# Performance work log

Hardware: AMD Instinct MI355X
Metric: run time of the kernel (lower is better)

Reference implementation:

```python
import jax, jax.numpy as jnp
from jax import lax

D_MODEL = 1024
BATCH = 16
SEQ = 2048
DEPTH = 2
DEC_BATCH = 2
DEC_SEQ = 8192

GRID_W = 64
HEAD_DIM = 64
ATT_HEADS = 8
ATT_KV_HEADS = 2
ATT_GROUPS = ATT_HEADS // ATT_KV_HEADS
Q_BLOCK = 128
ROPE_THETA = 10000.0
GLA_HEADS = 4
GLA_DK = 64
GLA_DV = 128
GLA_GATE_RANK = 16
GLA_GATE_TAU = 16.0
GLA_CHUNK = 64
RET_HEADS = 4
RET_DK = 64
RET_DV = 128
RET_CHUNK = 128
BRANCH_W = 512
N_BRANCH = 3
D_FF = 4 * D_MODEL
EPS = 1e-6

IN_SPLITS = (ATT_HEADS * HEAD_DIM, ATT_KV_HEADS * HEAD_DIM, ATT_KV_HEADS * HEAD_DIM,
             GLA_HEADS * GLA_DK, GLA_HEADS * GLA_DK, GLA_HEADS * GLA_DV, 2 * GLA_GATE_RANK, GLA_HEADS * GLA_DV,
             RET_HEADS * RET_DK, RET_HEADS * RET_DK, RET_HEADS * RET_DV, RET_HEADS * RET_DV)
IN_WIDTH = sum(IN_SPLITS)


def rms_norm(x, g):
    xf = x.astype(jnp.float32)
    y = xf * lax.rsqrt(jnp.mean(xf * xf, axis=-1, keepdims=True) + EPS)
    return (y * g.astype(jnp.float32)).astype(x.dtype)


def head_group_norm(x):
    xf = x.astype(jnp.float32)
    mu = jnp.mean(xf, axis=-1, keepdims=True)
    xc = xf - mu
    return xc * lax.rsqrt(jnp.mean(xc * xc, axis=-1, keepdims=True) + EPS)


def split_columns(p):
    out, start = [], 0
    for w in IN_SPLITS:
        out.append(p[..., start:start + w])
        start += w
    return out


def axial_rope_tables(seq_len):
    rows = seq_len // GRID_W
    row_ids = jnp.repeat(jnp.arange(rows), GRID_W).astype(jnp.float32)
    col_ids = jnp.tile(jnp.arange(GRID_W), rows).astype(jnp.float32)
    axis_dim = HEAD_DIM // 2
    inv = ROPE_THETA ** (-jnp.arange(0, axis_dim, 2, dtype=jnp.float32) / axis_dim)
    ang_r = row_ids[:, None] * inv[None, :]
    ang_c = col_ids[:, None] * inv[None, :]
    ang_r = jnp.concatenate([ang_r, ang_r], axis=-1)
    ang_c = jnp.concatenate([ang_c, ang_c], axis=-1)
    return (jnp.cos(ang_r), jnp.sin(ang_r), jnp.cos(ang_c), jnp.sin(ang_c))


def _rotate(x, cos, sin):
    x1, x2 = jnp.split(x, 2, axis=-1)
    rot = jnp.concatenate([-x2, x1], axis=-1)
    return x * cos[:, None, :] + rot * sin[:, None, :]


def apply_axial_rope(x, rope):
    cos_r, sin_r, cos_c, sin_c = rope
    xr, xc = jnp.split(x, 2, axis=-1)
    return jnp.concatenate([_rotate(xr, cos_r, sin_r), _rotate(xc, cos_c, sin_c)], axis=-1).astype(x.dtype)


def gqa_attention(q, k, v):
    B, S = q.shape[0], q.shape[1]
    nb = S // Q_BLOCK
    qb = q.reshape(B, nb, Q_BLOCK, ATT_KV_HEADS, ATT_GROUPS, HEAD_DIM).transpose(1, 0, 2, 3, 4, 5)
    scale = HEAD_DIM ** -0.5

    def block(qi):
        s = jnp.einsum('bqhgd,bkhd->bhgqk', qi, k, preferred_element_type=jnp.float32) * scale
        p = jax.nn.softmax(s, axis=-1)
        return jnp.einsum('bhgqk,bkhd->bqhgd', p.astype(v.dtype), v)

    o = lax.map(block, qb)
    return o.transpose(1, 0, 2, 3, 4, 5).reshape(B, S, ATT_HEADS * HEAD_DIM)


def gla_scan(q, k, v, log_a):
    B, H, S, dk = q.shape
    dv = v.shape[-1]
    C = GLA_CHUNK
    n = S // C
    chunk = lambda t: t.reshape(B, H, n, C, t.shape[-1]).transpose(2, 0, 1, 3, 4)
    causal = jnp.tril(jnp.ones((C, C), dtype=bool))
    mid = C // 2 - 1

    def step(state, inp):
        qi, ki, vi, ai = inp
        qf, kf, vf = qi.astype(jnp.float32), ki.astype(jnp.float32), vi.astype(jnp.float32)
        b = jnp.cumsum(ai, axis=-2)
        b_ref = b[..., mid:mid + 1, :]
        q_in = qf * jnp.exp(b - b_ref)
        k_in = kf * jnp.exp(b_ref - b)
        s = jnp.where(causal, jnp.einsum('bhid,bhjd->bhij', q_in, k_in), 0.0)
        intra = jnp.einsum('bhij,bhjv->bhiv', s, vf)
        inter = jnp.einsum('bhid,bhdv->bhiv', qf * jnp.exp(b), state)
        b_last = b[..., -1:, :]
        new = state * jnp.exp(b_last[..., 0, :])[..., :, None] + jnp.einsum(
            'bhjd,bhjv->bhdv', kf * jnp.exp(b_last - b), vf)
        return new, intra + inter

    state0 = jnp.zeros((B, H, dk, dv), jnp.float32)
    _, o = lax.scan(step, state0, (chunk(q), chunk(k), chunk(v), chunk(log_a)))
    return o.transpose(1, 2, 0, 3, 4).reshape(B, H, S, dv)


def retention_scan(q, k, v, log_gamma):
    B, H, S, dk = q.shape
    dv = v.shape[-1]
    C = RET_CHUNK
    n = S // C
    chunk = lambda t: t.reshape(B, H, n, C, t.shape[-1]).transpose(2, 0, 1, 3, 4)
    idx = jnp.arange(C, dtype=jnp.float32)
    diff = idx[:, None] - idx[None, :]
    lg = log_gamma[:, None, None]
    decay_mask = jnp.where(diff >= 0, jnp.exp(lg * jnp.maximum(diff, 0.0)), 0.0)
    q_decay = jnp.exp(log_gamma[:, None] * (idx + 1.0))[:, :, None]
    k_decay = jnp.exp(log_gamma[:, None] * (C - 1.0 - idx))[:, :, None]
    chunk_decay = jnp.exp(log_gamma * C)[:, None, None]

    def step(state, inp):
        qi, ki, vi = inp
        qf, kf, vf = qi.astype(jnp.float32), ki.astype(jnp.float32), vi.astype(jnp.float32)
        s = jnp.einsum('bhid,bhjd->bhij', qf, kf) * decay_mask
        intra = jnp.einsum('bhij,bhjv->bhiv', s, vf)
        inter = jnp.einsum('bhid,bhdv->bhiv', qf, state) * q_decay
        new = state * chunk_decay + jnp.einsum('bhjd,bhjv->bhdv', kf * k_decay, vf)
        return new, intra + inter

    state0 = jnp.zeros((B, H, dk, dv), jnp.float32)
    _, o = lax.scan(step, state0, (chunk(q), chunk(k), chunk(v)))
    return o.transpose(1, 2, 0, 3, 4).reshape(B, H, S, dv)


def _flip(t):
    return jnp.flip(t, axis=2)


def mixer(xn, w_in, q_gain, k_gain, gla_w_gate, gla_b_gate, gla_gain, w_branch, w_merge, w_out, rope):
    B, S, D = xn.shape
    f32 = jnp.float32
    aq, ak, av, gq, gk, gv, ga, gg, rq, rk, rv, rg = split_columns(xn @ w_in)
    to_heads = lambda t, h: t.reshape(B, S, h, -1).transpose(0, 2, 1, 3)

    q = apply_axial_rope(rms_norm(aq.reshape(B, S, ATT_HEADS, HEAD_DIM), q_gain), rope)
    k = apply_axial_rope(rms_norm(ak.reshape(B, S, ATT_KV_HEADS, HEAD_DIM), k_gain), rope)
    v = av.reshape(B, S, ATT_KV_HEADS, HEAD_DIM)
    o_att = gqa_attention(q, k, v)

    gq_h = to_heads(gq, GLA_HEADS) * (GLA_DK ** -0.5)
    gk_h = to_heads(gk, GLA_HEADS)
    gv_h = to_heads(gv, GLA_HEADS)
    z = ga.astype(f32)
    la_f = jax.nn.log_sigmoid(z[..., :GLA_GATE_RANK] @ gla_w_gate[0].astype(f32)
                              + gla_b_gate[0].astype(f32)) / GLA_GATE_TAU
    la_b = jax.nn.log_sigmoid(z[..., GLA_GATE_RANK:] @ gla_w_gate[1].astype(f32)
                              + gla_b_gate[1].astype(f32)) / GLA_GATE_TAU
    la_f, la_b = to_heads(la_f, GLA_HEADS), to_heads(la_b, GLA_HEADS)
    o_g = gla_scan(gq_h, gk_h, gv_h, la_f) + _flip(
        gla_scan(_flip(gq_h), _flip(gk_h), _flip(gv_h), _flip(la_b)))
    o_g = rms_norm(o_g, gla_gain).transpose(0, 2, 1, 3).reshape(B, S, GLA_HEADS * GLA_DV)
    o_gla = (o_g * jax.nn.silu(gg.astype(f32))).astype(xn.dtype)

    rq_h = to_heads(apply_axial_rope(rq.reshape(B, S, RET_HEADS, RET_DK), rope), RET_HEADS)
    rk_h = to_heads(apply_axial_rope(rk.reshape(B, S, RET_HEADS, RET_DK), rope), RET_HEADS) * (RET_DK ** -0.5)
    rv_h = to_heads(rv, RET_HEADS)
    lg_f = jnp.log(1.0 - 2.0 ** (-5.0 - jnp.arange(RET_HEADS, dtype=f32)))
    lg_b = lg_f[::-1]
    o_r = retention_scan(rq_h, rk_h, rv_h, lg_f) + _flip(
        retention_scan(_flip(rq_h), _flip(rk_h), _flip(rv_h), lg_b))
    o_r = head_group_norm(o_r).transpose(0, 2, 1, 3).reshape(B, S, RET_HEADS * RET_DV)
    o_ret = (o_r * jax.nn.silu(rg.astype(f32))).astype(xn.dtype)

    gates = jax.nn.sigmoid((xn @ w_merge).astype(f32)).reshape(B, S, N_BRANCH, D)
    branches = (o_att, o_gla, o_ret)
    merged = gates[:, :, 0] * (branches[0] @ w_branch[0]).astype(f32)
    for i in range(1, N_BRANCH):
        merged = merged + gates[:, :, i] * (branches[i] @ w_branch[i]).astype(f32)
    return merged.astype(xn.dtype) @ w_out


def squared_relu_mlp(x, w_up, w_down):
    h = jax.nn.relu(x @ w_up)
    return (h * h) @ w_down


def trunk(x, norm_mix, norm_mlp, w_in, attn_q_norm, attn_k_norm, gla_w_gate, gla_b_gate,
          gla_out_norm, w_branch, w_merge, w_out, w_up, w_down, norm_final):
    rope = axial_rope_tables(x.shape[1])
    for l in range(DEPTH):
        h = x + mixer(rms_norm(x, norm_mix[l]), w_in[l], attn_q_norm[l], attn_k_norm[l],
                      gla_w_gate[l], gla_b_gate[l], gla_out_norm[l], w_branch[l], w_merge[l], w_out[l], rope)
        x = h + squared_relu_mlp(rms_norm(h, norm_mlp[l]), w_up[l], w_down[l])
    return rms_norm(x, norm_final)


def setup_inputs(seed: int = 0) -> dict:
    key = jax.random.key(seed)
    ks = jax.random.split(key, 20)
    f32 = jnp.float32
    nrm = lambda k, shape, scale: jax.random.normal(k, shape, f32) * scale
    gain = lambda k, shape: 1.0 + 0.02 * jax.random.normal(k, shape, f32)
    return {
        "x_prompt": jax.random.normal(ks[0], (BATCH, SEQ, D_MODEL), f32),
        "x_sample": jax.random.normal(ks[1], (DEC_BATCH, DEC_SEQ, D_MODEL), f32),
        "norm_mix": gain(ks[2], (DEPTH, D_MODEL)),
        "norm_mlp": gain(ks[3], (DEPTH, D_MODEL)),
        "w_in": nrm(ks[4], (DEPTH, D_MODEL, IN_WIDTH), D_MODEL ** -0.5),
        "attn_q_norm": gain(ks[5], (DEPTH, HEAD_DIM)),
        "attn_k_norm": gain(ks[6], (DEPTH, HEAD_DIM)),
        "gla_w_gate": nrm(ks[7], (DEPTH, 2, GLA_GATE_RANK, GLA_HEADS * GLA_DK), GLA_GATE_RANK ** -0.5),
        "gla_b_gate": nrm(ks[8], (DEPTH, 2, GLA_HEADS * GLA_DK), 0.1),
        "gla_out_norm": gain(ks[9], (DEPTH, GLA_DV)),
        "w_branch": nrm(ks[10], (DEPTH, N_BRANCH, BRANCH_W, D_MODEL), BRANCH_W ** -0.5),
        "w_merge": nrm(ks[11], (DEPTH, D_MODEL, N_BRANCH * D_MODEL), D_MODEL ** -0.5),
        "w_out": nrm(ks[12], (DEPTH, D_MODEL, D_MODEL), D_MODEL ** -0.5),
        "w_up": nrm(ks[13], (DEPTH, D_MODEL, D_FF), D_MODEL ** -0.5),
        "w_down": nrm(ks[14], (DEPTH, D_FF, D_MODEL), D_FF ** -0.5),
        "norm_final": gain(ks[15], (D_MODEL,)),
    }


def reference(x_prompt, x_sample, norm_mix, norm_mlp, w_in, attn_q_norm, attn_k_norm, gla_w_gate,
              gla_b_gate, gla_out_norm, w_branch, w_merge, w_out, w_up, w_down, norm_final):
    y_prompt = trunk(x_prompt, norm_mix, norm_mlp, w_in, attn_q_norm, attn_k_norm, gla_w_gate, gla_b_gate,
                     gla_out_norm, w_branch, w_merge, w_out, w_up, w_down, norm_final)
    y_sample = trunk(x_sample, norm_mix, norm_mlp, w_in, attn_q_norm, attn_k_norm, gla_w_gate, gla_b_gate,
                     gla_out_norm, w_branch, w_merge, w_out, w_up, w_down, norm_final)
    return (y_prompt, y_sample)
```

## Files before the change

kernel.hip:

```cpp
#include <hip/hip_runtime.h>
#include <hip/hip_cooperative_groups.h>
#include <cstdio>
#include <cstdint>
namespace cg = cooperative_groups;
namespace pg8 {
#define PG8_LAS __attribute__((address_space(3)))
typedef unsigned short bf16_t;
typedef short bf16x8 __attribute__((ext_vector_type(8)));
typedef float f32x4 __attribute__((ext_vector_type(4)));
typedef unsigned u32x4 __attribute__((ext_vector_type(4)));
constexpr int BM = 256, BK = 64, HALF = 128, HTB = HALF * BK * 2  , STAGE_BYTES = 8 * HTB, NXCD = 8, WGM = 8;

__host__ __device__ __forceinline__ int lds_byte(int r, int c) { const int st = (r >> 4) * 2 + (c >> 5), rr = r & 15, cc = c & 31, ob = rr * 64 + cc * 2; return st * 1024 + (ob ^ (((ob >> 9) & 1) << 5)); }
__host__ __device__ __forceinline__ void stage_rc(int b, int& R, int& C) { const int st = b / 1024, sb = b % 1024, swz = sb ^ (((sb >> 9) & 1) << 5); R = (st >> 1) * 16 + swz / 64; C = (st & 1) * 32 + (swz % 64) / 2; }
__host__ __device__ __forceinline__ int perm32(int rho) { const int n = rho >> 4, i = rho & 15; return 8 * (i >> 2) + 4 * n + (i & 3); }

struct Unit { int pm, pn; };
struct Gemm { const bf16_t* A; const bf16_t* Bt; int M, N, K; int a_grp; size_t a_grp_bytes; };

struct StaticOrder {
    int nM, nN, nwg, G, c;
    __host__ __device__ void init(int M, int N, int G_, int c_) { nM = M / BM; nN = N / BM; nwg = nM * nN; G = G_; c = c_; }
    __host__ __device__ bool next(int i, Unit& u) const {
        const long L = (long)i * G + c; if (L >= nwg) return false;
// ... 391 lines not shown
  if(hi==0)wsf[32+r32]=l_reg;asm volatile("s_waitcnt lgkmcnt(0)":::"memory");
  float rli[16];
  #pragma unroll
  for(int r=0;r<16;++r)rli[r]=__builtin_amdgcn_rcpf(wsf[32+crow(r,hi)]);
  bf16*Ow=Ou+(long)(wid*QBLK)*PO;
  { bf16*stg=(bf16*)(shm+LDS_OST)+wid*2048;
    #pragma unroll
    for(int r=0;r<16;++r){const int orow=crow(r,hi);
      #pragma unroll
      for(int d0=0;d0<2;++d0)stg[orow*64+d0*32+r32]=__float2bfloat16(o[d0][r]*rli[r]);}
    asm volatile("s_waitcnt lgkmcnt(0)":::"memory");
    #pragma unroll
    for(int i=0;i<4;++i){const int row=i*8+(lane>>3),ch=lane&7; const u32x4 v=*(const u32x4*)(stg+row*64+ch*8); ATTN_STORE16(Ow+(long)row*PO+ch*8,v);} }
  asm volatile("s_waitcnt lgkmcnt(0)\n\ts_barrier":::"memory");
  #undef DMA_K
  #undef DMA_V
  #undef CMASK
  #undef START
  #undef RESC
  #undef ROT
}
constexpr int ATTN_LDS_BYTES=LDS_BYTES;
#undef SBAR
#undef WAIT_BAR
}
#define GAS __attribute__((address_space(1)))
#define LAS __attribute__((address_space(3)))
typedef unsigned short bf16;
typedef unsigned v4u __attribute__((ext_vector_type(4)));
typedef unsigned v2u __attribute__((ext_vector_type(2)));
typedef float f32x4 __attribute__((ext_vector_type(4)));
typedef short bf16x8 __attribute__((ext_vector_type(8)));
#define LDS_WAIT() asm volatile("s_waitcnt lgkmcnt(0)" ::: "memory")

constexpr int NWAVES = 8;
constexpr int DM = 1024, FF = 4096, DEPTH = 2;
constexpr int MH = 24576, MP = 16384;
constexpr int SP = 2048, SS = 8192;
constexpr int PW = 4096, INW = 3872;
constexpr int C_AQ = 0, C_AK = 512, C_AV = 640, C_GQ = 768, C_GK = 1024, C_GV = 1280, C_GA = 1792, C_GG = 1824, C_RQ = 2336, C_RK = 2592, C_RV = 2848, C_RG = 3360;
constexpr float EPS = 1e-6f;
constexpr float ATT_C2 = 0.125f * 1.4426950408889634f;

constexpr size_t MiB = 1u << 20;
constexpr size_t WS_CTL = 0, CTL_ZERO_BYTES = 65536;
constexpr int CW_BAR = 4096;
constexpr size_t WS_W = 1 * MiB, LW = 35 * MiB;
constexpr size_t OW_IN = 0, OW_MERGE = 8 * MiB, OW_BR = 14 * MiB, OW_OUT = 17 * MiB, OW_UP = 19 * MiB, OW_DOWN = 27 * MiB;
constexpr size_t WS_XN = 71 * MiB;
constexpr size_t WS_PROJ = 119 * MiB;
constexpr size_t WS_MERGED = WS_PROJ + 144 * MiB;
constexpr size_t WS_OBUF = 311 * MiB;
constexpr size_t OB1 = (size_t)MH * 512;
constexpr size_t WS_END = 431 * MiB;

constexpr int RING_BYTES = 131072, MISC_OFF = RING_BYTES + 320, LDS_BYTES = 147456;

__device__ __forceinline__ unsigned f2bf(float f) { unsigned u = __builtin_bit_cast(unsigned, f); return (u + 0x7fffu + ((u >> 16) & 1u)) >> 16; }
__device__ __forceinline__ unsigned pk2(float lo, float hi) { return f2bf(lo) | (f2bf(hi) << 16); }
__device__ __forceinline__ float bf_lo(unsigned w) { return __builtin_bit_cast(float, w << 16); }
__device__ __forceinline__ float bf_hi(unsigned w) { return __builtin_bit_cast(float, w & 0xffff0000u); }
__device__ __forceinline__ float bf1(unsigned short h) { return __builtin_bit_cast(float, (unsigned)h << 16); }
__device__ __forceinline__ void unpack8(const v4u w, float (&v)[8]) { v[0] = bf_lo(w.x); v[1] = bf_hi(w.x); v[2] = bf_lo(w.y); v[3] = bf_hi(w.y); v[4] = bf_lo(w.z); v[5] = bf_hi(w.z); v[6] = bf_lo(w.w); v[7] = bf_hi(w.w); }
__device__ __forceinline__ v4u pack8(const float (&v)[8]) { v4u w; w.x = pk2(v[0], v[1]); w.y = pk2(v[2], v[3]); w.z = pk2(v[4], v[5]); w.w = pk2(v[6], v[7]); return w; }
__device__ __forceinline__ float wave_sum(float v) {
#pragma unroll
    for (int o = 1; o < 64; o <<= 1) v += __shfl_xor(v, o);
    return v;
}
__device__ __forceinline__ float sigmoidf_fast(float a) { return __builtin_amdgcn_rcpf(1.0f + __builtin_amdgcn_exp2f(-1.4426950408889634f * a)); }

__device__ __forceinline__ void p0_transpose_item(const float* W, int K, int N, bf16* WT, int row_off, LAS float* scr, int item, int lane) {
    const int nblk = N / 32, kb = item / nblk, nb = item % nblk, k0 = 64 * kb, n0 = 32 * nb;
#pragma unroll 8
    for (int i = 0; i < 32; ++i) { const int kk = 2 * i + (lane >> 5); scr[kk * 33 + (lane & 31)] = W[(size_t)(k0 + kk) * N + n0 + (lane & 31)]; }
    LDS_WAIT(); asm volatile("" ::: "memory");
    const int c = lane & 7;
#pragma unroll
    for (int j = 0; j < 4; ++j) { const int n = (lane >> 3) + 8 * j; const LAS float* s = scr + (8 * c) * 33 + n;
        v4u o; o.x = pk2(s[0 * 33], s[1 * 33]); o.y = pk2(s[2 * 33], s[3 * 33]); o.z = pk2(s[4 * 33], s[5 * 33]); o.w = pk2(s[6 * 33], s[7 * 33]);
        *(v4u*)(WT + (size_t)(row_off + n0 + n) * K + k0 + 8 * c) = o; }
    LDS_WAIT(); asm volatile("" ::: "memory");
}

__device__ __forceinline__ void norm_rows(const float* xp, const float* xs, const float* gain, bf16* XN, int gw, int NGW, int lane_in) {
    int lane = lane_in; asm volatile("" : "+v"(lane)); asm volatile("" : "+s"(gw));
    f32x4 g[4];
#pragma unroll
    for (int j = 0; j < 4; ++j) g[j] = *((const f32x4*)gain + lane + 64 * j);
    for (int m = gw; m < MH; m += NGW) {
        const float* xrow = m < MP ? xp + (size_t)m * DM : xs + (size_t)(m - MP) * DM;
        const f32x4* xr = (const f32x4*)xrow + lane;
        f32x4 v[4]; float s = 0.f;
#pragma unroll
        for (int j = 0; j < 4; ++j) { v[j] = xr[64 * j]; s += (v[j].x * v[j].x + v[j].y * v[j].y) + (v[j].z * v[j].z + v[j].w * v[j].w); }
        const float rstd = 1.0f / sqrtf(wave_sum(s) * (1.f / DM) + EPS);
        unsigned long long* o8 = (unsigned long long*)(XN + (size_t)m * DM) + lane;
#pragma unroll
        for (int j = 0; j < 4; ++j) { const f32x4 y = v[j] * rstd * g[j]; o8[64 * j] = (unsigned long long)pk2(y.x, y.y) | ((unsigned long long)pk2(y.z, y.w) << 32); }
    }
}
__device__ __forceinline__ void final_norm(float* out, const float* gain, int gw, int NGW, int lane_in) {
    int lane = lane_in; asm volatile("" : "+v"(lane)); asm volatile("" : "+s"(gw));
    f32x4 g[4];
#pragma unroll
    for (int j = 0; j < 4; ++j) g[j] = *((const f32x4*)gain + lane + 64 * j);
    for (int m = gw; m < 2 * MH; m += NGW) {
// ... 46 lines not shown
          for (int e = 0; e < 8; ++e) s += v[e] * v[e];
          const float rstd = 1.0f / sqrtf(sum8lanes(s) * (1.f / 64.f) + EPS);
#pragma unroll
          for (int e = 0; e < 8; ++e) v[e] = v[e] * rstd * gk[e];
          rope8(v, lane, t);
          if (lane < 16) *(v4u*)(row + C_AK + 8 * l2) = pack8(v); }
        { const int l2 = lane & 31;
          if (lane < 32) { v4u w = *(const v4u*)(row + C_GQ + 8 * l2); float v[8]; unpack8(w, v);
#pragma unroll
              for (int e = 0; e < 8; ++e) v[e] *= 0.125f;
              *(v4u*)(row + C_GQ + 8 * l2) = pack8(v); }
          bf16* p = row + (lane < 32 ? C_RQ : C_RK) + 8 * l2;
          v4u w = *(const v4u*)p; float v[8]; unpack8(w, v);
          rope8(v, lane, t);
          const float sc = lane < 32 ? 1.0f : 0.125f;
#pragma unroll
          for (int e = 0; e < 8; ++e) v[e] *= sc;
          *(v4u*)p = pack8(v); }
    }
}

__device__ __forceinline__ float sum16lanes(float s) { s += __shfl_xor(s, 1); s += __shfl_xor(s, 2); s += __shfl_xor(s, 4); s += __shfl_xor(s, 8); return s; }
__device__ __forceinline__ void e2_rows(const bf16* proj, bf16* obuf, const float* ggain, int gw, int NGW, int lane_in) {
    int lane = lane_in; asm volatile("" : "+v"(lane)); asm volatile("" : "+s"(gw));
    float gn[8];
#pragma unroll
    for (int e = 0; e < 8; ++e) gn[e] = ggain[8 * (lane & 15) + e];
    for (int m = gw; m < MH; m += NGW) {
        const bf16* prow = proj + (size_t)m * PW; const size_t o = (size_t)m * 512 + 8 * lane;
        { float a[8], b[8], g[8]; unpack8(*(const v4u*)(obuf + 1 * OB1 + o), a); unpack8(*(const v4u*)(obuf + 3 * OB1 + o), b); unpack8(*(const v4u*)(prow + C_GG + 8 * lane), g);
          float s = 0.f;
#pragma unroll
          for (int e = 0; e < 8; ++e) { a[e] += b[e]; s += a[e] * a[e]; }
          const float rstd = 1.0f / sqrtf(sum16lanes(s) * (1.f / 128.f) + EPS);
#pragma unroll
          for (int e = 0; e < 8; ++e) a[e] = a[e] * rstd * gn[e] * (g[e] * sigmoidf_fast(g[e]));
          *(v4u*)(obuf + 1 * OB1 + o) = pack8(a); }
        { float a[8], b[8], g[8]; unpack8(*(const v4u*)(obuf + 2 * OB1 + o), a); unpack8(*(const v4u*)(obuf + 4 * OB1 + o), b); unpack8(*(const v4u*)(prow + C_RG + 8 * lane), g);
          float s = 0.f;
#pragma unroll
          for (int e = 0; e < 8; ++e) { a[e] += b[e]; s += a[e]; }
          const float mu = sum16lanes(s) * (1.f / 128.f); float q = 0.f;
#pragma unroll
          for (int e = 0; e < 8; ++e) { a[e] -= mu; q += a[e] * a[e]; }
          const float rstd = 1.0f / sqrtf(sum16lanes(q) * (1.f / 128.f) + EPS);
#pragma unroll
          for (int e = 0; e < 8; ++e) a[e] = a[e] * rstd * (g[e] * sigmoidf_fast(g[e]));
          *(v4u*)(obuf + 2 * OB1 + o) = pack8(a); }
    }
}

constexpr int SC_LD = 72;
constexpr int SC_QIN = 0, SC_KIN = 9216, SC_QB = 18432, SC_KDT = 27648, SC_SM = 36864, SC_VT = 46080, SC_TOT = 64512, SC_DEC = 66560, SC_ZS = 66816, SC_END = 70912;
template <bool GLA> __device__ __forceinline__ void scan_unit(LAS unsigned char* shm, const bf16* proj, bf16* outb, int row0, int len, int h, int dir,
                                                              const float* wg, const float* bg, float lgam) {
    int tid_ = threadIdx.x; asm volatile("" : "+v"(tid_)); const int tid = tid_, lane = tid & 63, wid = __builtin_amdgcn_readfirstlane(tid >> 6), fr = lane & 15, fq = lane >> 4;
    const int cq = (GLA ? C_GQ : C_RQ) + h * 64, ck = (GLA ? C_GK : C_RK) + h * 64, cv = (GLA ? C_GV : C_RV) + h * 128, cz = C_GA + dir * 16;
    LAS bf16* qin = (LAS bf16*)(shm + SC_QIN); LAS bf16* kin = (LAS bf16*)(shm + SC_KIN); LAS bf16* qb = (LAS bf16*)(shm + SC_QB);
    LAS bf16* kdT = (LAS bf16*)(shm + SC_KDT); LAS bf16* sm = (LAS bf16*)(shm + SC_SM); LAS bf16* vT = (LAS bf16*)(shm + SC_VT);
    LAS float* tot = (LAS float*)(shm + SC_TOT); LAS float* dec = (LAS float*)(shm + SC_DEC); LAS float* zs = (LAS float*)(shm + SC_ZS);
    const int nch = len >> 6;
    float w[16]; float bias = 0.f;
    if (GLA) {
#pragma unroll
        for (int r = 0; r < 16; ++r) w[r] = wg[r * 256 + h * 64 + lane];
        bias = bg[h * 64 + lane];
    }
    f32x4 S[4];
#pragma unroll
    for (int i = 0; i < 4; ++i) S[i] = (f32x4){0.f, 0.f, 0.f, 0.f};
    unsigned short qr[8], kr[8]; v4u vr0, vr1, zr;
    unsigned short qn[8], kn[8]; v4u vn0, vn1, zn;
#define SC_ROW(c, i) (dir == 0 ? row0 + (c) * 64 + (i) : row0 + len - 1 - ((c) * 64 + (i)))
#define SC_LOAD(c, Q, K, V0, V1, Z) do { \
        _Pragma("unroll") for (int e = 0; e < 8; ++e) { const bf16* rp = proj + (size_t)SC_ROW(c, 8 * wid + e) * PW; Q[e] = rp[cq + lane]; K[e] = rp[ck + lane]; } \
        { const bf16* rp = proj + (size_t)SC_ROW(c, lane) * PW + cv + 16 * wid; V0 = *(const v4u*)rp; V1 = *(const v4u*)(rp + 8); } \
        if (GLA) { if (tid < 128) Z = *(const v4u*)(proj + (size_t)SC_ROW(c, tid >> 1) * PW + cz + 8 * (tid & 1)); } } while (0)
    zr = (v4u){0u, 0u, 0u, 0u}; zn = zr;
    SC_LOAD(0, qr, kr, vr0, vr1, zr);
    for (int c = 0; c < nch; ++c) {
        float la[8];
        if (GLA) {
            if (tid < 128) { float z[8]; unpack8(zr, z); LAS float* zp = zs + (tid >> 1) * 16 + 8 * (tid & 1);
                *(LAS f32x4*)zp = (f32x4){z[0], z[1], z[2], z[3]}; *(LAS f32x4*)(zp + 4) = (f32x4){z[4], z[5], z[6], z[7]}; }
            __syncthreads();
#pragma unroll
            for (int e = 0; e < 8; ++e) { const LAS f32x4* zp = (const LAS f32x4*)(zs + (8 * wid + e) * 16); float a = bias;
#pragma unroll
                for (int r4 = 0; r4 < 4; ++r4) { const f32x4 zz = zp[r4]; a += zz.x * w[4 * r4] + zz.y * w[4 * r4 + 1] + zz.z * w[4 * r4 + 2] + zz.w * w[4 * r4 + 3]; }
                la[e] = (fminf(a, 0.f) - __logf(1.0f + __expf(-fabsf(a)))) * 0.0625f; }
        } else {
#pragma unroll
            for (int e = 0; e < 8; ++e) la[e] = lgam;
        }
        float p[8]; p[0] = la[0];
#pragma unroll
        for (int e = 1; e < 8; ++e) p[e] = p[e - 1] + la[e];
        tot[wid * 64 + lane] = p[7];
        __syncthreads();
        float off = 0.f, bref = 0.f, blast = 0.f;
#pragma unroll
        for (int g = 0; g < 8; ++g) { const float tg = tot[g * 64 + lane]; if (g < wid) off += tg; if (g < 4) bref += tg; blast += tg; }
        {
            unsigned kdp[4];
            float kdv[8];
#pragma unroll
            for (int e = 0; e < 8; ++e) { const float b = off + p[e], q = bf1(qr[e]), k = bf1(kr[e]); const int i = 8 * wid + e;
                qin[i * SC_LD + lane] = (bf16)f2bf(q * __expf(b - bref));
                kin[i * SC_LD + lane] = (bf16)f2bf(k * __expf(bref - b));
                qb[i * SC_LD + lane] = (bf16)f2bf(q * __expf(b));
                kdv[e] = k * __expf(blast - b); }
#pragma unroll
            for (int e = 0; e < 4; ++e) kdp[e] = pk2(kdv[2 * e], kdv[2 * e + 1]);
            *(LAS v4u*)(kdT + lane * SC_LD + 8 * wid) = (v4u){kdp[0], kdp[1], kdp[2], kdp[3]};
            if (wid == 0) dec[lane] = __expf(blast);
            const unsigned vw[8] = {vr0.x, vr0.y, vr0.z, vr0.w, vr1.x, vr1.y, vr1.z, vr1.w};
#pragma unroll
            for (int e = 0; e < 8; ++e) { vT[(16 * wid + 2 * e) * SC_LD + lane] = (bf16)(vw[e] & 0xffffu); vT[(16 * wid + 2 * e + 1) * SC_LD + lane] = (bf16)(vw[e] >> 16); }
        }
        __syncthreads();
        if (c + 1 < nch) SC_LOAD(c + 1, qn, kn, vn0, vn1, zn);
#pragma unroll
        for (int tt = 0; tt < 2; ++tt) { const int idx = 2 * wid + tt, ti = idx >> 2, tj = idx & 3;
            f32x4 a = (f32x4){0.f, 0.f, 0.f, 0.f};
            if (tj <= ti) {
#pragma unroll
                for (int ks = 0; ks < 2; ++ks) { const bf16x8 A = *(const LAS bf16x8*)(qin + (ti * 16 + fr) * SC_LD + 32 * ks + 8 * fq), B = *(const LAS bf16x8*)(kin + (tj * 16 + fr) * SC_LD + 32 * ks + 8 * fq);
                    a = __builtin_amdgcn_mfma_f32_16x16x32_bf16(A, B, a, 0, 0, 0); } }
            const int j = tj * 16 + fr;
#pragma unroll
            for (int r = 0; r < 4; ++r) { const int i = ti * 16 + 4 * fq + r; sm[i * SC_LD + j] = (bf16)f2bf(j <= i ? a[r] : 0.f); } }
        __syncthreads();
        {
            bf16x8 bv[2];
#pragma unroll
            for (int ks = 0; ks < 2; ++ks) bv[ks] = *(const LAS bf16x8*)(vT + (16 * wid + fr) * SC_LD + 32 * ks + 8 * fq);
            f32x4 o[4];
#pragma unroll
            for (int ib = 0; ib < 4; ++ib) { o[ib] = (f32x4){0.f, 0.f, 0.f, 0.f};
#pragma unroll
                for (int ks = 0; ks < 2; ++ks) { const bf16x8 A = *(const LAS bf16x8*)(sm + (ib * 16 + fr) * SC_LD + 32 * ks + 8 * fq); o[ib] = __builtin_amdgcn_mfma_f32_16x16x32_bf16(A, bv[ks], o[ib], 0, 0, 0); } }
#pragma unroll
            for (int ks = 0; ks < 2; ++ks) {
                v4u sw; sw.x = pk2(S[2 * ks][0], S[2 * ks][1]); sw.y = pk2(S[2 * ks][2], S[2 * ks][3]); sw.z = pk2(S[2 * ks + 1][0], S[2 * ks + 1][1]); sw.w = pk2(S[2 * ks + 1][2], S[2 * ks + 1][3]);
                const bf16x8 Bs = __builtin_bit_cast(bf16x8, sw);
#pragma unroll
                for (int ib = 0; ib < 4; ++ib) { const v2u lo = *(const LAS v2u*)(qb + (ib * 16 + fr) * SC_LD + 32 * ks + 4 * fq), hi = *(const LAS v2u*)(qb + (ib * 16 + fr) * SC_LD + 32 * ks + 16 + 4 * fq);
                    const bf16x8 A = __builtin_bit_cast(bf16x8, ((v4u){lo.x, lo.y, hi.x, hi.y})); o[ib] = __builtin_amdgcn_mfma_f32_16x16x32_bf16(A, Bs, o[ib], 0, 0, 0); } }
#pragma unroll
            for (int ib = 0; ib < 4; ++ib)
#pragma unroll
                for (int r = 0; r < 4; ++r) { const int i = ib * 16 + 4 * fq + r; outb[(size_t)SC_ROW(c, i) * 512 + h * 128 + 16 * wid + fr] = (bf16)f2bf(o[ib][r]); }
#pragma unroll
            for (int db = 0; db < 4; ++db) {
#pragma unroll
                for (int r = 0; r < 4; ++r) S[db][r] *= dec[db * 16 + 4 * fq + r];
#pragma unroll
                for (int ks = 0; ks < 2; ++ks) { const bf16x8 A = *(const LAS bf16x8*)(kdT + (db * 16 + fr) * SC_LD + 32 * ks + 8 * fq); S[db] = __builtin_amdgcn_mfma_f32_16x16x32_bf16(A, bv[ks], S[db], 0, 0, 0); } }
        }
#pragma unroll
        for (int e = 0; e < 8; ++e) { qr[e] = qn[e]; kr[e] = kn[e]; }
        vr0 = vn0; vr1 = vn1; zr = zn;
    }
    __syncthreads();
#undef SC_ROW
#undef SC_LOAD
}

#define XB_TMO      128
#define XB_XCNT(j)  (256  + 64 * (j))
#define XB_XSUB(j)  (1280 + 64 * (j))
#define XB_XGEN(j)  (2304 + 64 * (j))
#define XB_TOP      3328
#define XB_TOPGEN   3392
#define XCD_BAR_WORDS 3456
#define XB_SPIN_CAP (1u << 18)

__device__ __forceinline__ unsigned xb_ld(unsigned* p)              { return __hip_atomic_load(p, __ATOMIC_RELAXED, __HIP_MEMORY_SCOPE_AGENT); }
__device__ __forceinline__ unsigned xb_add(unsigned* p, unsigned v) { return __hip_atomic_fetch_add(p, v, __ATOMIC_RELAXED, __HIP_MEMORY_SCOPE_AGENT); }
__device__ __forceinline__ unsigned xb_xcc_id() { return (unsigned)__builtin_amdgcn_s_getreg((3 << 11) | 20) & 0xFu; }
#define XB_SPIN(cond, bar) do { unsigned _sp = 0; while (cond) { __builtin_amdgcn_s_sleep(1); \
    if ((++_sp & 255u) == 0u) { if (xb_ld(&(bar)[XB_TMO])) break; if (_sp > XB_SPIN_CAP) { atomicAdd(&(bar)[XB_TMO], 1u); break; } } } } while (0)

struct XcdBarrier {
    unsigned* bar; unsigned x;
    volatile LAS unsigned* st;
};

__device__ __forceinline__ XcdBarrier xcd_barrier_post(unsigned* bar, volatile LAS unsigned* st) {
    XcdBarrier b; b.bar = bar; b.x = xb_xcc_id(); b.st = st;
    if (threadIdx.x == 0) (void)xb_add(&bar[XB_XCNT(b.x)], 1u);
    return b;
}
__device__ __forceinline__ void xcd_barrier_complete(unsigned* bar, unsigned x, unsigned& nloc, unsigned& nx) {
    const unsigned G = gridDim.x * gridDim.y * gridDim.z;
    unsigned sum, cnt, mine, sp = 0u;
    for (;;) {
        sum = 0u; cnt = 0u; mine = 0u;
#pragma unroll
        for (unsigned j = 0; j < 16; ++j) { const unsigned c = xb_ld(&bar[XB_XCNT(j)]); sum += c; cnt += (c > 0u) ? 1u : 0u; mine = (j == x) ? c : mine; }
        if (sum == G) break;
        __builtin_amdgcn_s_sleep(1);
        if ((++sp & 255u) == 0u) { if (xb_ld(&bar[XB_TMO])) break; if (sp > XB_SPIN_CAP) { atomicAdd(&bar[XB_TMO], 1u); break; } }
    }
    nloc = mine > 0u ? mine : 1u; nx = cnt > 0u ? cnt : 1u;
}

__device__ __forceinline__ void xcd_barrier(const XcdBarrier& b) {
    asm volatile("s_waitcnt vmcnt(0)" ::: "memory");
    __syncthreads();
    if (threadIdx.x == 0) {
        unsigned* bar = b.bar;
        __builtin_amdgcn_s_waitcnt(0);
        unsigned nloc = b.st[0], nx = b.st[1];
        if (nloc == 0u) { xcd_barrier_complete(bar, b.x, nloc, nx); b.st[0] = nloc; b.st[1] = nx; }
        const unsigned old = xb_add(&bar[XB_XSUB(b.x)], 1u);
        const unsigned gen = old / nloc;
        if (old + 1u == (gen + 1u) * nloc) {
            __builtin_amdgcn_fence(__ATOMIC_RELEASE, "agent");
            asm volatile("s_waitcnt vmcnt(0)" ::: "memory");
            const unsigned og = xb_add(&bar[XB_TOP], 1u);
            const unsigned tg = og / nx;
            if (og + 1u == (tg + 1u) * nx) xb_add(&bar[XB_TOPGEN], 1u);
            else XB_SPIN(xb_ld(&bar[XB_TOPGEN]) == tg, bar);
            __builtin_amdgcn_fence(__ATOMIC_ACQUIRE, "agent");
            xb_add(&bar[XB_XGEN(b.x)], 1u);
            asm volatile("s_waitcnt vmcnt(0)" ::: "memory");
        } else {
            XB_SPIN(xb_ld(&bar[XB_XGEN(b.x)]) == gen, bar);
            __builtin_amdgcn_fence(__ATOMIC_ACQUIRE, "agent");
            asm volatile("s_waitcnt vmcnt(0)" ::: "memory");
        }
    }
    __syncthreads();
}

struct Args { const float* in[16]; float* out; unsigned char* ws; };
__global__ void __launch_bounds__(NWAVES * 64, 2) hybrid_fwd(Args args) {
    extern __shared__ __attribute__((aligned(16))) unsigned char lds[];
    cg::grid_group grid = cg::this_grid();
    LAS unsigned char* L = (LAS unsigned char*)lds;
    volatile LAS unsigned* MISC = (volatile LAS unsigned*)(L + MISC_OFF);
    const int tid = threadIdx.x, lane = tid & 63, wave = __builtin_amdgcn_readfirstlane(tid >> 6);
    const int G = gridDim.x, bx = blockIdx.x;
    const int vcu = (G % 8 == 0) ? (bx % 8) * (G / 8) + bx / 8 : bx;
    const int gw = vcu * NWAVES + wave, NGW = G * NWAVES;
    unsigned char* ws = args.ws;
    unsigned* ctl = (unsigned*)(ws + WS_CTL);
    bf16* XN = (bf16*)(ws + WS_XN); bf16* PROJ = (bf16*)(ws + WS_PROJ); bf16* MERGED = (bf16*)(ws + WS_MERGED); bf16* OBUF = (bf16*)(ws + WS_OBUF);
    float* ACCF = (float*)(ws + WS_OBUF);
    float* out = args.out;
    for (int u = tid; u < (LDS_BYTES - RING_BYTES) / 4; u += NWAVES * 64) ((LAS unsigned*)(L + RING_BYTES))[u] = 0u;
    __syncthreads();
    XcdBarrier bar = xcd_barrier_post(ctl + CW_BAR, MISC + 8);

    {
        LAS float* scr = (LAS float*)(L + wave * 16384);
        for (int l = 0; l < DEPTH; ++l) {
            unsigned char* wl = ws + WS_W + (size_t)l * LW;
            const float* src[8] = {args.in[4] + (size_t)l * DM * INW, args.in[11] + (size_t)l * DM * 3 * DM, args.in[10] + (size_t)(l * 3 + 0) * 512 * DM, args.in[10] + (size_t)(l * 3 + 1) * 512 * DM,
                                   args.in[10] + (size_t)(l * 3 + 2) * 512 * DM, args.in[12] + (size_t)l * DM * DM, args.in[13] + (size_t)l * DM * FF, args.in[14] + (size_t)l * FF * DM};
            const int Ks[8] = {DM, DM, 512, 512, 512, DM, DM, FF}, Ns[8] = {INW, 3 * DM, DM, DM, DM, DM, FF, DM}, roff[8] = {0, 0, 0, DM, 2 * DM, 0, 0, 0};
            const size_t doff[8] = {OW_IN, OW_MERGE, OW_BR, OW_BR, OW_BR, OW_OUT, OW_UP, OW_DOWN};
#pragma unroll
            for (int mi = 0; mi < 8; ++mi) {
                const int nit = (Ks[mi] / 64) * (Ns[mi] / 32);
                for (int it = gw; it < nit; it += NGW) p0_transpose_item(src[mi], Ks[mi], Ns[mi], (bf16*)(wl + doff[mi]), roff[mi], scr, it, lane);
            }
            v4u* z = (v4u*)(wl + OW_IN + (size_t)INW * DM * 2);
            for (int i = gw * 64 + lane; i < (PW - INW) * DM * 2 / 16; i += NGW * 64) z[i] = (v4u){0u, 0u, 0u, 0u};
        }
    }
    grid.sync();

    for (int l = 0; l < DEPTH; ++l) {
        unsigned char* wl = ws + WS_W + (size_t)l * LW;
        const bf16* Win_t = (const bf16*)(wl + OW_IN); const bf16* Wmerge_t = (const bf16*)(wl + OW_MERGE); const bf16* Wbr_t = (const bf16*)(wl + OW_BR);
        const bf16* Wout_t = (const bf16*)(wl + OW_OUT); const bf16* Wup_t = (const bf16*)(wl + OW_UP); const bf16* Wdown_t = (const bf16*)(wl + OW_DOWN);
        for (int hf = 0; hf < 2; ++hf) {
            float* op = out + (size_t)hf * MP * DM; float* os = out + (size_t)(2 * MP + hf * SS) * DM;
            const float* xp = l == 0 ? args.in[0] + (size_t)hf * MP * DM : op; const float* xs = l == 0 ? args.in[1] + (size_t)hf * SS * DM : os;
            norm_rows(xp, xs, args.in[2] + l * DM, XN, gw, NGW, lane);
            xcd_barrier(bar);
            { pg8::Gemm g{XN, Win_t, MH, PW, DM, 1 << 30, 0}; pg8::StaticOrder S; S.init(MH, PW, G, bx);
              pg8::EpiBf16<0> E{PROJ, PW, 0, 0};
              pg8::gemm_phase<pg8::EpiBf16<0>, pg8::StaticOrder, true, true>(L, g, S, E); }
            xcd_barrier(bar);
            e1_rows(PROJ, args.in[5] + l * 64, args.in[6] + l * 64, gw, NGW, lane);
            xcd_barrier(bar);
            {
                unsigned* qctr = ctl + 64 * (1 + l * 2 + hf);
                for (;;) {
                    if (tid == 0) MISC[0] = atomicAdd(qctr, 1u);
                    __syncthreads();
                    const int u = (int)MISC[0];
                    __syncthreads();
                    if (u >= 912) break;
                    if (u < 144) {
                        int row0, len, r;
                        if (u < 16) { row0 = MP; len = SS; r = u; } else { const int s2 = u - 16; row0 = (s2 >> 4) * SP; len = SP; r = s2 & 15; }
                        const int mixer = r >> 3, h = (r >> 1) & 3, dir = r & 1;
                        if (mixer == 0) scan_unit<true>(L, PROJ, OBUF + (size_t)(1 + 2 * dir) * OB1, row0, len, h, dir, args.in[7] + (size_t)(l * 2 + dir) * 16 * 256, args.in[8] + (size_t)(l * 2 + dir) * 256, 0.f);
                        else { const int hh = dir == 0 ? h : 3 - h; const float lg = __logf(1.0f - __builtin_amdgcn_exp2f(-5.0f - (float)hh));
                               scan_unit<false>(L, PROJ, OBUF + (size_t)(2 + 2 * dir) * OB1, row0, len, h, dir, nullptr, nullptr, lg); }
                    } else {
                        const int au = u - 144; int row0, nt, hk, qb, hq;
                        if (au < 256) { row0 = MP; nt = SS / 64; hk = au >> 7; qb = (au >> 2) & 31; hq = au & 3; }
                        else { const int a2 = au - 256, r = a2 & 63; row0 = (a2 >> 6) * SP; nt = SP / 64; hk = r >> 5; qb = (r >> 2) & 7; hq = r & 3; }
                        const int h = hk * 4 + hq;
                        const attn_body::bf16* P = (const attn_body::bf16*)PROJ;
                        attn_body::attn_unit<8>(P + (size_t)(row0 + qb * 256) * PW + C_AQ + h * 64, P + (size_t)row0 * PW + C_AK + hk * 64, P + (size_t)row0 * PW + C_AV + hk * 64,
                                                (attn_body::bf16*)OBUF + (size_t)(row0 + qb * 256) * 512 + h * 64, nt, (char*)lds);
                    }
                }
            }
            xcd_barrier(bar);
            e2_rows(PROJ, OBUF, args.in[9] + l * 128, gw, NGW, lane);
            xcd_barrier(bar);
            { pg8::Gemm g{OBUF, Wbr_t, MH, 3 * DM, 512, 4, OB1 * 2}; pg8::StaticOrder S; S.init(MH, 3 * DM, G, bx);
              pg8::EpiBf16<0> E{PROJ, DM, DM, (size_t)MH * DM};
              pg8::gemm_phase<pg8::EpiBf16<0>, pg8::StaticOrder, true, true>(L, g, S, E); }
            xcd_barrier(bar);
            { pg8::Gemm g{XN, Wmerge_t, MH, 3 * DM, DM, 1 << 30, 0}; pg8::MergeOrder S; S.init(MH, G, bx);
              pg8::EpiMerge E{PROJ, (size_t)MH * DM, ACCF, MERGED};
              pg8::gemm_phase<pg8::EpiMerge, pg8::MergeOrder, true, true>(L, g, S, E); }
            xcd_barrier(bar);
            { pg8::Gemm g{MERGED, Wout_t, MH, DM, DM, 1 << 30, 0}; pg8::StaticOrder S; S.init(MH, DM, G, bx);
              pg8::EpiRes E{xp, xs, op, os};
              pg8::gemm_phase<pg8::EpiRes, pg8::StaticOrder, true, true>(L, g, S, E); }
            xcd_barrier(bar);
            norm_rows(op, os, args.in[3] + l * DM, XN, gw, NGW, lane);
            xcd_barrier(bar);
            { pg8::Gemm g{XN, Wup_t, MH, FF, DM, 1 << 30, 0}; pg8::StaticOrder S; S.init(MH, FF, G, bx);
              pg8::EpiBf16<2> E{PROJ, FF, 0, 0};
              pg8::gemm_phase<pg8::EpiBf16<2>, pg8::StaticOrder, true, true>(L, g, S, E); }
            xcd_barrier(bar);
            { pg8::Gemm g{PROJ, Wdown_t, MH, DM, FF, 1 << 30, 0}; pg8::StaticOrder S; S.init(MH, DM, G, bx);
              pg8::EpiRes E{op, os, op, os};
              pg8::gemm_phase<pg8::EpiRes, pg8::StaticOrder, true, true>(L, g, S, E); }
            xcd_barrier(bar);
        }
    }
    final_norm(out, args.in[15], gw, NGW, lane);
}

extern "C" void kernel_launch(void* const* d_in, const int* in_sizes, int n_in, void* d_out, int out_size, void* d_ws, size_t ws_size, hipStream_t stream) {
    static int grid = 0;
    if (grid == 0) {
        if (n_in != 16 || out_size != 2 * MH * DM || ws_size < WS_END) { fprintf(stderr, "kernel_launch: unexpected shapes (n_in %d, out %d, ws %zu)\n", n_in, out_size, ws_size); grid = -1; return; }
        int dev = 0, cus = 0, per_cu = 0;
        if (hipGetDevice(&dev) != hipSuccess || hipDeviceGetAttribute(&cus, hipDeviceAttributeMultiprocessorCount, dev) != hipSuccess) { grid = -1; return; }
        if (hipFuncSetAttribute((const void*)hybrid_fwd, hipFuncAttributeMaxDynamicSharedMemorySize, LDS_BYTES) != hipSuccess) { fprintf(stderr, "kernel_launch: hipFuncSetAttribute failed\n"); grid = -1; return; }
        if (hipOccupancyMaxActiveBlocksPerMultiprocessor(&per_cu, (const void*)hybrid_fwd, NWAVES * 64, LDS_BYTES) != hipSuccess || per_cu < 1) { fprintf(stderr, "kernel_launch: occupancy query says %d\n", per_cu); per_cu = 1; }
        (void)hipGetLastError();
        grid = cus;
    }
    if (grid < 0) return;
    if (hipMemsetAsync((char*)d_ws + WS_CTL, 0, CTL_ZERO_BYTES, stream) != hipSuccess) { fprintf(stderr, "kernel_launch: memset failed\n"); return; }
    Args a{};
    for (int i = 0; i < 16; ++i) a.in[i] = (const float*)d_in[i];
    a.out = (float*)d_out; a.ws = (unsigned char*)d_ws;
    void* kargs[] = {&a};
    const hipError_t le = hipLaunchCooperativeKernel((const void*)hybrid_fwd, dim3(grid), dim3(NWAVES * 64), kargs, LDS_BYTES, stream);
    if (le != hipSuccess) fprintf(stderr, "kernel_launch: cooperative launch failed: %s (grid %d)\n", hipGetErrorName(le), grid);
}
```

Baseline: 8.061 ms.

## Split long sequential scans into segments with two-pass state propagation

Each GLA and retention scan is split into 16-chunk segments. A first pass computes only the per-segment end state and total decay, storing them in workspace alongside attention units. A second pass rebuilds each segment's initial state from the stored states of earlier segments and produces the outputs. This shortens the serial critical path of the long 8192-row scans, which otherwise left cores idle at the end of the mixer phase. The cost is an extra grid barrier, redundant key/value loads, and extra global state traffic.

```diff
diff --git a/kernel.hip b/kernel.hip
--- a/kernel.hip
+++ b/kernel.hip
@@ -467,7 +467,8 @@
 constexpr size_t WS_MERGED = WS_PROJ + 144 * MiB;
 constexpr size_t WS_OBUF = 311 * MiB;
 constexpr size_t OB1 = (size_t)MH * 512;
-constexpr size_t WS_END = 431 * MiB;
+constexpr size_t WS_SCF = 431 * MiB, WS_SCD = 443 * MiB;
+constexpr size_t WS_END = 444 * MiB;
 
 constexpr int RING_BYTES = 131072, MISC_OFF = RING_BYTES + 320, LDS_BYTES = 147456;
 
@@ -620,14 +621,13 @@
 
 constexpr int SC_LD = 72;
 constexpr int SC_QIN = 0, SC_KIN = 9216, SC_QB = 18432, SC_KDT = 27648, SC_SM = 36864, SC_VT = 46080, SC_TOT = 64512, SC_DEC = 66560, SC_ZS = 66816, SC_END = 70912;
-template <bool GLA> __device__ __forceinline__ void scan_unit(LAS unsigned char* shm, const bf16* proj, bf16* outb, int row0, int len, int h, int dir,
-                                                              const float* wg, const float* bg, float lgam) {
+template <bool GLA, bool STATE_ONLY> __device__ __forceinline__ void scan_unit(LAS unsigned char* shm, const bf16* proj, bf16* outb, int row0, int len, int h, int dir,
+                                                              const float* wg, const float* bg, float lgam, int c0, int c1, const float* Fprev, const float* Dprev, int nprev, float* Fout, float* Dout) {
     int tid_ = threadIdx.x; asm volatile("" : "+v"(tid_)); const int tid = tid_, lane = tid & 63, wid = __builtin_amdgcn_readfirstlane(tid >> 6), fr = lane & 15, fq = lane >> 4;
     const int cq = (GLA ? C_GQ : C_RQ) + h * 64, ck = (GLA ? C_GK : C_RK) + h * 64, cv = (GLA ? C_GV : C_RV) + h * 128, cz = C_GA + dir * 16;
     LAS bf16* qin = (LAS bf16*)(shm + SC_QIN); LAS bf16* kin = (LAS bf16*)(shm + SC_KIN); LAS bf16* qb = (LAS bf16*)(shm + SC_QB);
     LAS bf16* kdT = (LAS bf16*)(shm + SC_KDT); LAS bf16* sm = (LAS bf16*)(shm + SC_SM); LAS bf16* vT = (LAS bf16*)(shm + SC_VT);
     LAS float* tot = (LAS float*)(shm + SC_TOT); LAS float* dec = (LAS float*)(shm + SC_DEC); LAS float* zs = (LAS float*)(shm + SC_ZS);
-    const int nch = len >> 6;
     float w[16]; float bias = 0.f;
     if (GLA) {
 #pragma unroll
@@ -637,16 +637,27 @@
     f32x4 S[4];
 #pragma unroll
     for (int i = 0; i < 4; ++i) S[i] = (f32x4){0.f, 0.f, 0.f, 0.f};
+    if (!STATE_ONLY) {
+        for (int s = 0; s < nprev; ++s) {
+#pragma unroll
+            for (int db = 0; db < 4; ++db)
+#pragma unroll
+                for (int r = 0; r < 4; ++r) { const int d = db * 16 + 4 * fq + r; S[db][r] = S[db][r] * Dprev[s * 64 + d] + Fprev[(size_t)s * 8192 + d * 128 + 16 * wid + fr]; }
+        }
+    }
+    float sumlog = 0.f;
     unsigned short qr[8], kr[8]; v4u vr0, vr1, zr;
     unsigned short qn[8], kn[8]; v4u vn0, vn1, zn;
 #define SC_ROW(c, i) (dir == 0 ? row0 + (c) * 64 + (i) : row0 + len - 1 - ((c) * 64 + (i)))
 #define SC_LOAD(c, Q, K, V0, V1, Z) do { \
-        _Pragma("unroll") for (int e = 0; e < 8; ++e) { const bf16* rp = proj + (size_t)SC_ROW(c, 8 * wid + e) * PW; Q[e] = rp[cq + lane]; K[e] = rp[ck + lane]; } \
+        _Pragma("unroll") for (int e = 0; e < 8; ++e) { const bf16* rp = proj + (size_t)SC_ROW(c, 8 * wid + e) * PW; if (!STATE_ONLY) Q[e] = rp[cq + lane]; K[e] = rp[ck + lane]; } \
         { const bf16* rp = proj + (size_t)SC_ROW(c, lane) * PW + cv + 16 * wid; V0 = *(const v4u*)rp; V1 = *(const v4u*)(rp + 8); } \
         if (GLA) { if (tid < 128) Z = *(const v4u*)(proj + (size_t)SC_ROW(c, tid >> 1) * PW + cz + 8 * (tid & 1)); } } while (0)
     zr = (v4u){0u, 0u, 0u, 0u}; zn = zr;
-    SC_LOAD(0, qr, kr, vr0, vr1, zr);
-    for (int c = 0; c < nch; ++c) {
+#pragma unroll
+    for (int e = 0; e < 8; ++e) { qr[e] = 0; qn[e] = 0; }
+    SC_LOAD(c0, qr, kr, vr0, vr1, zr);
+    for (int c = c0; c < c1; ++c) {
         float la[8];
         if (GLA) {
             if (tid < 128) { float z[8]; unpack8(zr, z); LAS float* zp = zs + (tid >> 1) * 16 + 8 * (tid & 1);
@@ -674,20 +685,23 @@
             float kdv[8];
 #pragma unroll
             for (int e = 0; e < 8; ++e) { const float b = off + p[e], q = bf1(qr[e]), k = bf1(kr[e]); const int i = 8 * wid + e;
+                if (!STATE_ONLY) {
                 qin[i * SC_LD + lane] = (bf16)f2bf(q * __expf(b - bref));
                 kin[i * SC_LD + lane] = (bf16)f2bf(k * __expf(bref - b));
-                qb[i * SC_LD + lane] = (bf16)f2bf(q * __expf(b));
+                qb[i * SC_LD + lane] = (bf16)f2bf(q * __expf(b)); }
                 kdv[e] = k * __expf(blast - b); }
 #pragma unroll
             for (int e = 0; e < 4; ++e) kdp[e] = pk2(kdv[2 * e], kdv[2 * e + 1]);
             *(LAS v4u*)(kdT + lane * SC_LD + 8 * wid) = (v4u){kdp[0], kdp[1], kdp[2], kdp[3]};
             if (wid == 0) dec[lane] = __expf(blast);
+            sumlog += blast;
             const unsigned vw[8] = {vr0.x, vr0.y, vr0.z, vr0.w, vr1.x, vr1.y, vr1.z, vr1.w};
 #pragma unroll
             for (int e = 0; e < 8; ++e) { vT[(16 * wid + 2 * e) * SC_LD + lane] = (bf16)(vw[e] & 0xffffu); vT[(16 * wid + 2 * e + 1) * SC_LD + lane] = (bf16)(vw[e] >> 16); }
         }
         __syncthreads();
-        if (c + 1 < nch) SC_LOAD(c + 1, qn, kn, vn0, vn1, zn);
+        if (c + 1 < c1) SC_LOAD(c + 1, qn, kn, vn0, vn1, zn);
+        if (!STATE_ONLY) {
 #pragma unroll
         for (int tt = 0; tt < 2; ++tt) { const int idx = 2 * wid + tt, ti = idx >> 2, tj = idx & 3;
             f32x4 a = (f32x4){0.f, 0.f, 0.f, 0.f};
@@ -699,10 +713,12 @@
 #pragma unroll
             for (int r = 0; r < 4; ++r) { const int i = ti * 16 + 4 * fq + r; sm[i * SC_LD + j] = (bf16)f2bf(j <= i ? a[r] : 0.f); } }
         __syncthreads();
+        }
         {
             bf16x8 bv[2];
 #pragma unroll
             for (int ks = 0; ks < 2; ++ks) bv[ks] = *(const LAS bf16x8*)(vT + (16 * wid + fr) * SC_LD + 32 * ks + 8 * fq);
+            if (!STATE_ONLY) {
             f32x4 o[4];
 #pragma unroll
             for (int ib = 0; ib < 4; ++ib) { o[ib] = (f32x4){0.f, 0.f, 0.f, 0.f};
@@ -719,6 +735,7 @@
             for (int ib = 0; ib < 4; ++ib)
 #pragma unroll
                 for (int r = 0; r < 4; ++r) { const int i = ib * 16 + 4 * fq + r; outb[(size_t)SC_ROW(c, i) * 512 + h * 128 + 16 * wid + fr] = (bf16)f2bf(o[ib][r]); }
+            }
 #pragma unroll
             for (int db = 0; db < 4; ++db) {
 #pragma unroll
@@ -729,6 +746,13 @@
 #pragma unroll
         for (int e = 0; e < 8; ++e) { qr[e] = qn[e]; kr[e] = kn[e]; }
         vr0 = vn0; vr1 = vn1; zr = zn;
+    }
+    if (STATE_ONLY) {
+#pragma unroll
+        for (int db = 0; db < 4; ++db)
+#pragma unroll
+            for (int r = 0; r < 4; ++r) Fout[(db * 16 + 4 * fq + r) * 128 + 16 * wid + fr] = S[db][r];
+        if (wid == 0) Dout[lane] = __expf(sumlog);
     }
     __syncthreads();
 #undef SC_ROW
@@ -817,6 +841,7 @@
     unsigned* ctl = (unsigned*)(ws + WS_CTL);
     bf16* XN = (bf16*)(ws + WS_XN); bf16* PROJ = (bf16*)(ws + WS_PROJ); bf16* MERGED = (bf16*)(ws + WS_MERGED); bf16* OBUF = (bf16*)(ws + WS_OBUF);
     float* ACCF = (float*)(ws + WS_OBUF);
+    float* SCF = (float*)(ws + WS_SCF); float* SCD = (float*)(ws + WS_SCD);
     float* out = args.out;
     for (int u = tid; u < (LDS_BYTES - RING_BYTES) / 4; u += NWAVES * 64) ((LAS unsigned*)(L + RING_BYTES))[u] = 0u;
     __syncthreads();
@@ -856,33 +881,51 @@
             xcd_barrier(bar);
             e1_rows(PROJ, args.in[5] + l * 64, args.in[6] + l * 64, gw, NGW, lane);
             xcd_barrier(bar);
-            {
-                unsigned* qctr = ctl + 64 * (1 + l * 2 + hf);
+            for (int pass = 0; pass < 2; ++pass) {
+                unsigned* qctr = ctl + 64 * (1 + (l * 2 + hf) * 2 + pass);
+                const int NU = pass == 0 ? 560 : 832;
                 for (;;) {
                     if (tid == 0) MISC[0] = atomicAdd(qctr, 1u);
                     __syncthreads();
                     const int u = (int)MISC[0];
                     __syncthreads();
-                    if (u >= 912) break;
-                    if (u < 144) {
-                        int row0, len, r;
-                        if (u < 16) { row0 = MP; len = SS; r = u; } else { const int s2 = u - 16; row0 = (s2 >> 4) * SP; len = SP; r = s2 & 15; }
+                    if (u >= NU) break;
+                    int kind, r = 0, seg = 0, row0 = 0, len = 0, slot0 = 0, au = 0;
+                    if (pass == 0) {
+                        if (u < 256) { kind = 1; au = u; }
+                        else if (u < 368) { kind = 0; r = (u - 256) / 7; seg = (u - 256) % 7; row0 = MP; len = SS; slot0 = r * 8; }
+                        else if (u < 496) { kind = 0; const int s2 = u - 368; r = s2 & 15; seg = 0; row0 = (s2 >> 4) * SP; len = SP; slot0 = 128 + s2 * 2; }
+                        else { kind = 1; au = 256 + (u - 496); }
+                    } else {
+                        if (u < 128) { kind = 0; r = u >> 3; seg = u & 7; row0 = MP; len = SS; slot0 = r * 8; }
+                        else if (u < 384) { kind = 0; const int s2 = (u - 128) >> 1; r = s2 & 15; seg = (u - 128) & 1; row0 = (s2 >> 4) * SP; len = SP; slot0 = 128 + s2 * 2; }
+                        else { kind = 1; au = 320 + (u - 384); }
+                    }
+                    if (kind == 0) {
                         const int mixer = r >> 3, h = (r >> 1) & 3, dir = r & 1;
-                        if (mixer == 0) scan_unit<true>(L, PROJ, OBUF + (size_t)(1 + 2 * dir) * OB1, row0, len, h, dir, args.in[7] + (size_t)(l * 2 + dir) * 16 * 256, args.in[8] + (size_t)(l * 2 + dir) * 256, 0.f);
-                        else { const int hh = dir == 0 ? h : 3 - h; const float lg = __logf(1.0f - __builtin_amdgcn_exp2f(-5.0f - (float)hh));
-                               scan_unit<false>(L, PROJ, OBUF + (size_t)(2 + 2 * dir) * OB1, row0, len, h, dir, nullptr, nullptr, lg); }
+                        float* Fs = SCF + (size_t)slot0 * 8192; float* Ds = SCD + (size_t)slot0 * 64;
+                        const int c0 = seg * 16, c1 = c0 + 16;
+                        if (mixer == 0) {
+                            const float* wgp = args.in[7] + (size_t)(l * 2 + dir) * 16 * 256; const float* bgp = args.in[8] + (size_t)(l * 2 + dir) * 256; bf16* ob = OBUF + (size_t)(1 + 2 * dir) * OB1;
+                            if (pass == 0) scan_unit<true, true>(L, PROJ, ob, row0, len, h, dir, wgp, bgp, 0.f, c0, c1, Fs, Ds, 0, Fs + (size_t)seg * 8192, Ds + seg * 64);
+                            else scan_unit<true, false>(L, PROJ, ob, row0, len, h, dir, wgp, bgp, 0.f, c0, c1, Fs, Ds, seg, nullptr, nullptr);
+                        } else {
+                            const int hh = dir == 0 ? h : 3 - h; const float lg = __logf(1.0f - __builtin_amdgcn_exp2f(-5.0f - (float)hh)); bf16* ob = OBUF + (size_t)(2 + 2 * dir) * OB1;
+                            if (pass == 0) scan_unit<false, true>(L, PROJ, ob, row0, len, h, dir, nullptr, nullptr, lg, c0, c1, Fs, Ds, 0, Fs + (size_t)seg * 8192, Ds + seg * 64);
+                            else scan_unit<false, false>(L, PROJ, ob, row0, len, h, dir, nullptr, nullptr, lg, c0, c1, Fs, Ds, seg, nullptr, nullptr);
+                        }
                     } else {
-                        const int au = u - 144; int row0, nt, hk, qb, hq;
+                        int nt, hk, qb, hq;
                         if (au < 256) { row0 = MP; nt = SS / 64; hk = au >> 7; qb = (au >> 2) & 31; hq = au & 3; }
-                        else { const int a2 = au - 256, r = a2 & 63; row0 = (a2 >> 6) * SP; nt = SP / 64; hk = r >> 5; qb = (r >> 2) & 7; hq = r & 3; }
+                        else { const int a2 = au - 256, rr = a2 & 63; row0 = (a2 >> 6) * SP; nt = SP / 64; hk = rr >> 5; qb = (rr >> 2) & 7; hq = rr & 3; }
                         const int h = hk * 4 + hq;
                         const attn_body::bf16* P = (const attn_body::bf16*)PROJ;
                         attn_body::attn_unit<8>(P + (size_t)(row0 + qb * 256) * PW + C_AQ + h * 64, P + (size_t)row0 * PW + C_AK + hk * 64, P + (size_t)row0 * PW + C_AV + hk * 64,
                                                 (attn_body::bf16*)OBUF + (size_t)(row0 + qb * 256) * 512 + h * 64, nt, (char*)lds);
                     }
                 }
+                xcd_barrier(bar);
             }
-            xcd_barrier(bar);
             e2_rows(PROJ, OBUF, args.in[9] + l * 128, gw, NGW, lane);
             xcd_barrier(bar);
             { pg8::Gemm g{OBUF, Wbr_t, MH, 3 * DM, 512, 4, OB1 * 2}; pg8::StaticOrder S; S.init(MH, 3 * DM, G, bx);
```

New measurement: 6.855 ms. 15.0% less time.
